# Optimization experiments

Measured on AMD Instinct MI355X. Metric: run time of the kernel, lower is better.

Reference implementation:

```python
"""Bidirectional hybrid encoder trunk: DEPTH layers, each with parallel head groups
(bidirectional chunked gated DeltaNet | bidirectional Hawk RG-LRU) sharing one combined
input projection and one output projection, followed by a ConvGLU channel mixer and a
Gemma-3n style gated per-layer input embedding, then a final RMSNorm.
Inputs: x (BATCH, SEQ, D_MODEL), p (DEPTH, BATCH, SEQ, PLE_DIM), weights stacked over DEPTH.
Output: (BATCH, SEQ, D_MODEL).
"""
import math
import jax, jax.numpy as jnp
from jax import lax


D_MODEL = 1024
BATCH = 32
SEQ = 2048
DEPTH = 4

D_MIX = D_MODEL
DN_HEADS = 4
DN_HEAD_DIM = 128
DN_WIDTH = DN_HEADS * DN_HEAD_DIM
LRU_WIDTH = D_MIX - DN_WIDTH
LRU_BLOCKS = 8
LRU_BLOCK = LRU_WIDTH // LRU_BLOCKS
LRU_C = 8.0
SHORT_CONV = 4
SHORT_CONV_LEFT = 2
FFN_CONV = 3
FFN_CONV_LEFT = 1
D_FF = 2816
PLE_DIM = 256
CHUNK = 64
EPS = 1e-6

Q_OFF = 0
K_OFF = DN_WIDTH
V_OFF = 2 * DN_WIDTH
Z_OFF = 3 * DN_WIDTH
BETA_OFF = 4 * DN_WIDTH
ALPHA_OFF = BETA_OFF + 2 * DN_HEADS
LX_OFF = ALPHA_OFF + 2 * DN_HEADS
LG_OFF = LX_OFF + LRU_WIDTH
IN_COLS = LG_OFF + LRU_WIDTH


def rmsnorm(x, g):
    x32 = x.astype(jnp.float32)
    y = x32 * lax.rsqrt(jnp.mean(x32 * x32, axis=-1, keepdims=True) + EPS)
    return (y * g.astype(jnp.float32)).astype(x.dtype)


def l2norm(x):
    x32 = x.astype(jnp.float32)
    return (x32 * lax.rsqrt(jnp.sum(x32 * x32, axis=-1, keepdims=True) + EPS)).astype(x.dtype)


def dwconv(x, w, left):
    k = w.shape[0]
    s = x.shape[1]
    xp = jnp.pad(x, ((0, 0), (left, k - 1 - left), (0, 0)))
    out = xp[:, 0:s] * w[0]
    for j in range(1, k):
        out = out + xp[:, j:j + s] * w[j]
    return out


def flip(t):
    return jnp.flip(t, axis=1)


def gated_delta_chunked(q, k, v, g, beta):
    B, S, H, Dk = q.shape
    Dv = v.shape[-1]
    N = S // CHUNK
    f32 = jnp.float32

    def chunks(t):
        t = t.astype(f32).reshape((B, N, CHUNK) + t.shape[2:])
        return jnp.moveaxis(t, 3, 1)

    qc = chunks(q) * (Dk ** -0.5)
    kc, vc, gc, bc = chunks(k), chunks(v), chunks(g), chunks(beta)
    gcum = jnp.cumsum(gc, axis=-1)
    idx = jnp.arange(CHUNK)
    incl = idx[:, None] >= idx[None, :]
    strict = idx[:, None] > idx[None, :]
    decay = jnp.exp(jnp.where(incl, gcum[..., :, None] - gcum[..., None, :], -jnp.inf))
    kb = kc * bc[..., None]
    a_mat = jnp.where(strict, jnp.einsum('bhnid,bhnjd->bhnij', kb, kc) * decay, 0.0)
    rhs = jnp.concatenate([vc * bc[..., None], kb * jnp.exp(gcum)[..., None]], axis=-1)
    sol = lax.linalg.triangular_solve(a_mat, rhs, left_side=True, lower=True, unit_diagonal=True)
    u, w = sol[..., :Dv], sol[..., Dv:]
    attn = jnp.einsum('bhnid,bhnjd->bhnij', qc, kc) * decay
    glast = gcum[..., -1:]
    q_dec = qc * jnp.exp(gcum)[..., None]
    k_dec = kc * jnp.exp(glast - gcum)[..., None]
    cdec = jnp.exp(glast[..., 0])
    xs = tuple(jnp.moveaxis(t, 2, 0) for t in (q_dec, k_dec, w, u, attn, cdec))

    def step(state, inp):
        qd, kd, wi, ui, ai, cd = inp
        v_new = ui - jnp.einsum('bhcd,bhde->bhce', wi, state)
        o = jnp.einsum('bhcd,bhde->bhce', qd, state) + jnp.einsum('bhij,bhje->bhie', ai, v_new)
        state = state * cd[..., None, None] + jnp.einsum('bhcd,bhce->bhde', kd, v_new)
        return state, o

    state0 = jnp.zeros((B, H, Dk, Dv), f32)
    _, o = lax.scan(step, state0, xs)
    o = jnp.transpose(o, (1, 0, 3, 2, 4)).reshape(B, S, H, Dv)
    return o.astype(v.dtype)


def rglru(x, wa, ba, wx, bx, lam):
    B, S, W = x.shape
    xr = x.reshape(B, S, LRU_BLOCKS, LRU_BLOCK)
    r = jax.nn.sigmoid(jnp.einsum('bsnc,ncd->bsnd', xr, wa).reshape(B, S, W) + ba)
    ig = jax.nn.sigmoid(jnp.einsum('bsnc,ncd->bsnd', xr, wx).reshape(B, S, W) + bx)
    log_a = -LRU_C * r.astype(jnp.float32) * jax.nn.softplus(-lam.astype(jnp.float32))
    a = jnp.exp(log_a)
    b = jnp.sqrt(-jnp.expm1(2.0 * log_a)) * (ig * x).astype(jnp.float32)

    def combine(e1, e2):
        a1, b1 = e1
        a2, b2 = e2
        return a1 * a2, a2 * b1 + b2

    _, h = lax.associative_scan(combine, (a, b), axis=1)
    return h.astype(x.dtype)


def setup_inputs(seed: int = 0) -> dict:
    key = jax.random.key(seed)
    ks = iter(jax.random.split(key, 32))
    f32 = jnp.float32

    def nrm(shape, scale):
        return scale * jax.random.normal(next(ks), shape, f32)

    def gain(shape):
        return 1.0 + nrm(shape, 0.02)

    L, H = DEPTH, DN_HEADS
    x = nrm((BATCH, SEQ, D_MODEL), 1.0)
    p = nrm((DEPTH, BATCH, SEQ, PLE_DIM), 1.0)
    norm1_g = gain((L, D_MODEL))
    w_in = nrm((L, D_MODEL, IN_COLS), D_MODEL ** -0.5)
    dn_conv_w = nrm((L, SHORT_CONV, 3 * DN_WIDTH), SHORT_CONV ** -0.5)
    dn_a_log = jnp.log(jax.random.uniform(next(ks), (L, 2, H), f32, 1.0, 16.0))
    dt = jnp.exp(jax.random.uniform(next(ks), (L, 2, H), f32, math.log(1e-3), math.log(1e-1)))
    dn_dt_bias = dt + jnp.log(-jnp.expm1(-dt))
    dn_norm_g = gain((L, DN_HEAD_DIM))
    lru_conv_w = nrm((L, SHORT_CONV, LRU_WIDTH), SHORT_CONV ** -0.5)
    lru_conv_b = nrm((L, LRU_WIDTH), 0.02)
    lru_wa = nrm((L, 2, LRU_BLOCKS, LRU_BLOCK, LRU_BLOCK), LRU_BLOCK ** -0.5)
    lru_ba = nrm((L, 2, LRU_WIDTH), 0.02)
    lru_wx = nrm((L, 2, LRU_BLOCKS, LRU_BLOCK, LRU_BLOCK), LRU_BLOCK ** -0.5)
    lru_bx = nrm((L, 2, LRU_WIDTH), 0.02)
    a0 = jax.random.uniform(next(ks), (L, 2, LRU_WIDTH), f32, 0.9, 0.999) ** (1.0 / LRU_C)
    lru_lambda = jnp.log(a0) - jnp.log1p(-a0)
    lru_norm_g = gain((L, LRU_WIDTH))
    w_out = nrm((L, D_MIX, D_MODEL), D_MIX ** -0.5)
    norm2_g = gain((L, D_MODEL))
    ffn_wg = nrm((L, D_MODEL, D_FF), D_MODEL ** -0.5)
    ffn_wu = nrm((L, D_MODEL, D_FF), D_MODEL ** -0.5)
    ffn_conv_w = nrm((L, FFN_CONV, D_FF), FFN_CONV ** -0.5)
    ffn_conv_b = nrm((L, D_FF), 0.02)
    ffn_wd = nrm((L, D_FF, D_MODEL), D_FF ** -0.5)
    ple_norm_g = gain((L, D_MODEL))
    ple_wg = nrm((L, D_MODEL, D_MODEL), D_MODEL ** -0.5)
    ple_bg = nrm((L, D_MODEL), 0.02)
    ple_wp = nrm((L, PLE_DIM, D_MODEL), PLE_DIM ** -0.5)
    final_g = gain((D_MODEL,))
    return {'x': x, 'p': p, 'norm1_g': norm1_g, 'w_in': w_in, 'dn_conv_w': dn_conv_w,
            'dn_a_log': dn_a_log, 'dn_dt_bias': dn_dt_bias, 'dn_norm_g': dn_norm_g,
            'lru_conv_w': lru_conv_w, 'lru_conv_b': lru_conv_b, 'lru_wa': lru_wa, 'lru_ba': lru_ba,
            'lru_wx': lru_wx, 'lru_bx': lru_bx, 'lru_lambda': lru_lambda, 'lru_norm_g': lru_norm_g,
            'w_out': w_out, 'norm2_g': norm2_g, 'ffn_wg': ffn_wg, 'ffn_wu': ffn_wu,
            'ffn_conv_w': ffn_conv_w, 'ffn_conv_b': ffn_conv_b, 'ffn_wd': ffn_wd,
            'ple_norm_g': ple_norm_g, 'ple_wg': ple_wg, 'ple_bg': ple_bg, 'ple_wp': ple_wp,
            'final_g': final_g}


def reference(x, p, norm1_g, w_in, dn_conv_w, dn_a_log, dn_dt_bias, dn_norm_g,
              lru_conv_w, lru_conv_b, lru_wa, lru_ba, lru_wx, lru_bx, lru_lambda, lru_norm_g,
              w_out, norm2_g, ffn_wg, ffn_wu, ffn_conv_w, ffn_conv_b, ffn_wd,
              ple_norm_g, ple_wg, ple_bg, ple_wp, final_g):
    B, S, _ = x.shape
    H, Dh = DN_HEADS, DN_HEAD_DIM
    r = x
    for i in range(DEPTH):
        h = rmsnorm(r, norm1_g[i])
        proj = h @ w_in[i]
        qkv = jax.nn.silu(dwconv(proj[..., Q_OFF:Z_OFF], dn_conv_w[i], SHORT_CONV_LEFT))
        q = l2norm(qkv[..., Q_OFF:K_OFF].reshape(B, S, H, Dh))
        k = l2norm(qkv[..., K_OFF:V_OFF].reshape(B, S, H, Dh))
        v = qkv[..., V_OFF:Z_OFF].reshape(B, S, H, Dh)
        z = proj[..., Z_OFF:BETA_OFF].reshape(B, S, H, Dh)
        beta = jax.nn.sigmoid(proj[..., BETA_OFF:ALPHA_OFF].reshape(B, S, 2, H))
        alpha = proj[..., ALPHA_OFF:LX_OFF].reshape(B, S, 2, H).astype(jnp.float32)
        g = -jnp.exp(dn_a_log[i].astype(jnp.float32)) * jax.nn.softplus(alpha + dn_dt_bias[i].astype(jnp.float32))
        o_f = gated_delta_chunked(q, k, v, g[:, :, 0], beta[:, :, 0])
        o_b = flip(gated_delta_chunked(flip(q), flip(k), flip(v), flip(g[:, :, 1]), flip(beta[:, :, 1])))
        dn_out = (rmsnorm(o_f + o_b, dn_norm_g[i]) * jax.nn.silu(z)).reshape(B, S, DN_WIDTH)
        xc = dwconv(proj[..., LX_OFF:LG_OFF], lru_conv_w[i], SHORT_CONV_LEFT) + lru_conv_b[i]
        h_f = rglru(xc, lru_wa[i, 0], lru_ba[i, 0], lru_wx[i, 0], lru_bx[i, 0], lru_lambda[i, 0])
        h_b = flip(rglru(flip(xc), lru_wa[i, 1], lru_ba[i, 1], lru_wx[i, 1], lru_bx[i, 1], lru_lambda[i, 1]))
        lru_out = rmsnorm(jax.nn.gelu(proj[..., LG_OFF:IN_COLS]) * (h_f + h_b), lru_norm_g[i])
        r = r + jnp.concatenate([dn_out, lru_out], axis=-1) @ w_out[i]
        h2 = rmsnorm(r, norm2_g[i])
        gate = dwconv(h2 @ ffn_wg[i], ffn_conv_w[i], FFN_CONV_LEFT) + ffn_conv_b[i]
        r = r + (jax.nn.gelu(gate) * (h2 @ ffn_wu[i])) @ ffn_wd[i]
        pg = jax.nn.sigmoid(rmsnorm(r, ple_norm_g[i]) @ ple_wg[i] + ple_bg[i])
        r = r + pg * (p[i] @ ple_wp[i])
    return rmsnorm(r, final_g)
```

## Files before the change

### kernel.hip

```cpp
#include <hip/hip_runtime.h>
#include <hip/hip_cooperative_groups.h>
#include <cstdio>
#include <cstdint>
namespace cg = cooperative_groups;

#define LAS __attribute__((address_space(3)))
typedef unsigned short bf16_t;
typedef short bf16x8 __attribute__((ext_vector_type(8)));
typedef short s16x4 __attribute__((ext_vector_type(4)));
typedef float f32x2 __attribute__((ext_vector_type(2)));
typedef float f32x4 __attribute__((ext_vector_type(4)));
typedef float f32x16 __attribute__((ext_vector_type(16)));
typedef unsigned u32x4 __attribute__((ext_vector_type(4)));
typedef unsigned u32x2 __attribute__((ext_vector_type(2)));
typedef __bf16 bfx2_t __attribute__((ext_vector_type(2)));

constexpr int M_TOK = 65536, DM = 1024, SEQ = 2048, NB = 32, NL = 4;
constexpr int FF = 2816, PLE = 256, INC = 3088;
constexpr float EPS = 1e-6f;

constexpr size_t MiB = 1u << 20;
constexpr size_t WS_SS = 0;
constexpr size_t WS_WIN = 4 * MiB;
constexpr size_t WS_WOUT = WS_WIN + 26 * MiB;
// ... 22 lines not shown

__device__ __forceinline__ unsigned pk2(float lo, float hi) { f32x2 v = {lo, hi}; bfx2_t b = __builtin_convertvector(v, bfx2_t); return __builtin_bit_cast(unsigned, b); }
__device__ __forceinline__ u32x2 pk4(f32x4 v) { u32x2 r; r.x = pk2(v[0], v[1]); r.y = pk2(v[2], v[3]); return r; }
__device__ __forceinline__ float bflo(unsigned w) { return __uint_as_float(w << 16); }
__device__ __forceinline__ float bfhi(unsigned w) { return __uint_as_float(w & 0xffff0000u); }
__device__ __forceinline__ float bf2f(unsigned short b) { return __uint_as_float((unsigned)b << 16); }
__device__ __forceinline__ float fexp(float x) { return __builtin_amdgcn_exp2f(x * 1.4426950408889634f); }
__device__ __forceinline__ float sigm(float x) { return __builtin_amdgcn_rcpf(1.0f + fexp(-x)); }
__device__ __forceinline__ float gelu_t(float x) { const float u = 1.5957691216057308f * (x + 0.044715f * x * x * x); return x * __builtin_amdgcn_rcpf(1.0f + fexp(-u)); }
__device__ __forceinline__ float softplus_f(float x) { return x > 20.f ? x : log1pf(expf(x)); }
__device__ __forceinline__ int swz128(int row, int col) { return row * 256 + ((((col >> 3) ^ (row & 15)) << 4) | ((col & 7) << 1)); }
__device__ __forceinline__ int swz64(int row, int col) { return row * 128 + ((((col >> 3) ^ (row & 7)) << 4) | ((col & 7) << 1)); }
__device__ __forceinline__ int crow(int r, int hi) { return (r & 3) + 8 * (r >> 2) + 4 * hi; }
#define MFMA16(a, b, c) __builtin_amdgcn_mfma_f32_16x16x32_bf16((a), (b), (c), 0, 0, 0)
#define MFMA32(a, b, c) __builtin_amdgcn_mfma_f32_32x32x16_bf16((a), (b), (c), 0, 0, 0)
__device__ __forceinline__ float rs_of(const float* ssp, int row) { const f32x4* p = (const f32x4*)(ssp + (size_t)row * 16); const f32x4 a = p[0], b = p[1], c = p[2], d = p[3];
    const float s = (((a[0] + a[1]) + (a[2] + a[3])) + ((b[0] + b[1]) + (b[2] + b[3]))) + (((c[0] + c[1]) + (c[2] + c[3])) + ((d[0] + d[1]) + (d[2] + d[3]))); return rsqrtf(s * (1.0f / 1024.0f) + EPS); }
#define LDS_FENCE() asm volatile("s_waitcnt lgkmcnt(0)" ::: "memory")

namespace pg8 {
#define PG8_LAS __attribute__((address_space(3)))
typedef unsigned short bf16_t;
typedef short bf16x8 __attribute__((ext_vector_type(8)));
typedef float f32x4 __attribute__((ext_vector_type(4)));
typedef unsigned u32x4 __attribute__((ext_vector_type(4)));
constexpr int BM = 256, BK = 64, HALF = 128, HTB = HALF * BK * 2  , STAGE_BYTES = 8 * HTB, NXCD = 8, WGM = 8;

__host__ __device__ __forceinline__ int lds_byte(int r, int c) { const int st = (r >> 4) * 2 + (c >> 5), rr = r & 15, cc = c & 31, ob = rr * 64 + cc * 2; return st * 1024 + (ob ^ (((ob >> 9) & 1) << 5)); }
__host__ __device__ __forceinline__ void stage_rc(int b, int& R, int& C) { const int st = b / 1024, sb = b % 1024, swz = sb ^ (((sb >> 9) & 1) << 5); R = (st >> 1) * 16 + swz / 64; C = (st & 1) * 32 + (swz % 64) / 2; }
__host__ __device__ __forceinline__ int perm32(int rho) { const int n = rho >> 4, i = rho & 15; return 8 * (i >> 2) + 4 * n + (i & 3); }

struct Unit { int pm, pn; };
// ... 124 lines not shown
#undef PG8_SB
#undef PG8_STAGE
#undef PG8_LDA
#undef PG8_LDB
#undef PG8_MMA
#undef PG8_WAIT_V
#undef PG8_WAIT_L
#undef PG8_BAR
#undef PG8_SCHED
}
}

using pg8::Unit;
struct EpiStore {
    static constexpr bool PERM = true, AFTER_DRAIN = false;
    const float* ss; bf16_t* base0; int ld0; bf16_t* base1; int ld1; int t1; float* gates; int t2;
    __device__ __forceinline__ void operator()(const f32x4 (&acc)[2][2][4][2], const Unit& u, int wr, int wc, int fr, int fq) const {
        const int row0 = u.pm * 256 + wr * 64 + fr; const int pn = u.pn;
        if (pn >= t2) {
            if (wc == 0 && fq < 2) {
#pragma unroll
                for (int ai = 0; ai < 2; ++ai)
#pragma unroll
                    for (int m = 0; m < 4; ++m) { const int row = row0 + ai * 128 + m * 16; const float s = ss ? rs_of(ss, row) : 1.f;
                        float* gp = gates + (size_t)row * 16 + 8 * fq; *(f32x4*)gp = acc[ai][0][m][0] * s; *(f32x4*)(gp + 4) = acc[ai][0][m][1] * s; }
            }
            return;
        }
        bf16_t* base; int ld, colt;
        if (pn >= t1) { base = base1; ld = ld1; colt = (pn - t1) * 256; } else { base = base0; ld = ld0; colt = pn * 256; }
        const int col0 = colt + wc * 32 + 8 * fq;
#pragma unroll
        for (int ai = 0; ai < 2; ++ai)
#pragma unroll
            for (int m = 0; m < 4; ++m) { const int row = row0 + ai * 128 + m * 16; const float s = ss ? rs_of(ss, row) : 1.f;
                bf16_t* rowp = base + (size_t)row * ld + col0;
#pragma unroll
                for (int bj = 0; bj < 2; ++bj) { const f32x4 v0 = acc[ai][bj][m][0] * s, v1 = acc[ai][bj][m][1] * s;
                    u32x4 w; w.x = pk2(v0[0], v0[1]); w.y = pk2(v0[2], v0[3]); w.z = pk2(v1[0], v1[1]); w.w = pk2(v1[2], v1[3]);
                    *(u32x4*)(rowp + bj * 128) = w; } }
    }
};

template <int MODE> struct EpiResid {
    static constexpr bool PERM = true, AFTER_DRAIN = false;
    const float* rin; float* rout; bf16_t* rb; float* ss_out; const float* ss_in; const float* bias; const bf16_t* pp;
    __device__ __forceinline__ void operator()(const f32x4 (&acc)[2][2][4][2], const Unit& u, int wr, int wc, int fr, int fq) const {
        const int row0 = u.pm * 256 + wr * 64 + fr; const int col0 = u.pn * 256 + wc * 32 + 8 * fq;
#pragma unroll
        for (int ai = 0; ai < 2; ++ai)
#pragma unroll
            for (int m = 0; m < 4; ++m) { const int row = row0 + ai * 128 + m * 16; float sq = 0.f;
                float sin_ = 1.f; if (MODE == 1) sin_ = rs_of(ss_in, row);
#pragma unroll
                for (int bj = 0; bj < 2; ++bj) { const size_t off = (size_t)row * 1024 + col0 + bj * 128;
                    f32x4 r0 = *(const f32x4*)(rin + off), r1 = *(const f32x4*)(rin + off + 4);
                    f32x4 a0 = acc[ai][bj][m][0], a1 = acc[ai][bj][m][1];
                    if (MODE == 1) { const f32x4 b0 = *(const f32x4*)(bias + col0 + bj * 128), b1 = *(const f32x4*)(bias + col0 + bj * 128 + 4);
                        const u32x4 pw = *(const u32x4*)(pp + off);
                        a0[0] = sigm(a0[0] * sin_ + b0[0]) * bflo(pw.x); a0[1] = sigm(a0[1] * sin_ + b0[1]) * bfhi(pw.x);
                        a0[2] = sigm(a0[2] * sin_ + b0[2]) * bflo(pw.y); a0[3] = sigm(a0[3] * sin_ + b0[3]) * bfhi(pw.y);
                        a1[0] = sigm(a1[0] * sin_ + b1[0]) * bflo(pw.z); a1[1] = sigm(a1[1] * sin_ + b1[1]) * bfhi(pw.z);
                        a1[2] = sigm(a1[2] * sin_ + b1[2]) * bflo(pw.w); a1[3] = sigm(a1[3] * sin_ + b1[3]) * bfhi(pw.w); }
                    r0 += a0; r1 += a1;
                    *(f32x4*)(rout + off) = r0; *(f32x4*)(rout + off + 4) = r1;
                    u32x4 w; w.x = pk2(r0[0], r0[1]); w.y = pk2(r0[2], r0[3]); w.z = pk2(r1[0], r1[1]); w.w = pk2(r1[2], r1[3]);
                    *(u32x4*)(rb + off) = w;
                    sq += (r0[0] * r0[0] + r0[1] * r0[1]) + (r0[2] * r0[2] + r0[3] * r0[3]) + (r1[0] * r1[0] + r1[1] * r1[1]) + (r1[2] * r1[2] + r1[3] * r1[3]); }
                sq += __shfl_xor(sq, 16); sq += __shfl_xor(sq, 32);
                if (fq == 0) ss_out[(size_t)row * 16 + u.pn * 4 + wc] = sq; }
    }
};

struct EpiGlu {
    static constexpr bool PERM = true, AFTER_DRAIN = false;
    const float* ss; const bf16_t* G; const float* cw; const float* cb; bf16_t* act;
    __device__ __forceinline__ void operator()(const f32x4 (&acc)[2][2][4][2], const Unit& u, int wr, int wc, int fr, int fq) const {
        const int row0 = u.pm * 256 + wr * 64 + fr; const int col0 = u.pn * 256 + wc * 32 + 8 * fq;
#pragma unroll
        for (int bj = 0; bj < 2; ++bj) { const int c = col0 + bj * 128;
            const f32x4 w0a = *(const f32x4*)(cw + c), w0b = *(const f32x4*)(cw + c + 4), w1a = *(const f32x4*)(cw + FF + c), w1b = *(const f32x4*)(cw + FF + c + 4);
            const f32x4 w2a = *(const f32x4*)(cw + 2 * FF + c), w2b = *(const f32x4*)(cw + 2 * FF + c + 4), bba = *(const f32x4*)(cb + c), bbb = *(const f32x4*)(cb + c + 4);
#pragma unroll
            for (int ai = 0; ai < 2; ++ai)
#pragma unroll
                for (int m = 0; m < 4; ++m) { const int row = row0 + ai * 128 + m * 16; const int t = row & (SEQ - 1);
                    const float s = rs_of(ss, row);
                    const bf16_t* gp = G + (size_t)row * FF + c;
                    const u32x4 gm = *(const u32x4*)gp; u32x4 gl = {0u, 0u, 0u, 0u}, gn = {0u, 0u, 0u, 0u};
                    if (t > 0) gl = *(const u32x4*)(gp - FF);
                    if (t < SEQ - 1) gn = *(const u32x4*)(gp + FF);
                    f32x4 ga, gb;
                    ga[0] = w0a[0] * bflo(gl.x) + w1a[0] * bflo(gm.x) + w2a[0] * bflo(gn.x) + bba[0];
                    ga[1] = w0a[1] * bfhi(gl.x) + w1a[1] * bfhi(gm.x) + w2a[1] * bfhi(gn.x) + bba[1];
                    ga[2] = w0a[2] * bflo(gl.y) + w1a[2] * bflo(gm.y) + w2a[2] * bflo(gn.y) + bba[2];
                    ga[3] = w0a[3] * bfhi(gl.y) + w1a[3] * bfhi(gm.y) + w2a[3] * bfhi(gn.y) + bba[3];
                    gb[0] = w0b[0] * bflo(gl.z) + w1b[0] * bflo(gm.z) + w2b[0] * bflo(gn.z) + bbb[0];
                    gb[1] = w0b[1] * bfhi(gl.z) + w1b[1] * bfhi(gm.z) + w2b[1] * bfhi(gn.z) + bbb[1];
                    gb[2] = w0b[2] * bflo(gl.w) + w1b[2] * bflo(gm.w) + w2b[2] * bflo(gn.w) + bbb[2];
                    gb[3] = w0b[3] * bfhi(gl.w) + w1b[3] * bfhi(gm.w) + w2b[3] * bfhi(gn.w) + bbb[3];
                    const f32x4 a0 = acc[ai][bj][m][0] * s, a1 = acc[ai][bj][m][1] * s;
                    u32x4 w; w.x = pk2(gelu_t(ga[0]) * a0[0], gelu_t(ga[1]) * a0[1]); w.y = pk2(gelu_t(ga[2]) * a0[2], gelu_t(ga[3]) * a0[3]);
                    w.z = pk2(gelu_t(gb[0]) * a1[0], gelu_t(gb[1]) * a1[1]); w.w = pk2(gelu_t(gb[2]) * a1[2], gelu_t(gb[3]) * a1[3]);
                    *(u32x4*)(act + (size_t)row * FF + c) = w; } }
    }
};

struct Params { const float* in[28]; float* out; unsigned char* ws; };
typedef LAS unsigned* PT;
__device__ __forceinline__ const float* pin(PT t, int k) { const unsigned lo = __builtin_amdgcn_readfirstlane(t[2 * k]), hi = __builtin_amdgcn_readfirstlane(t[2 * k + 1]); return (const float*)(((unsigned long long)hi << 32) | lo); }
__device__ __forceinline__ float* pout(PT t) { return (float*)pin(t, 28); }
__device__ __forceinline__ unsigned char* pws(PT t) { return (unsigned char*)pin(t, 29); }
enum { I_X = 0, I_P, I_N1G, I_WIN, I_DNCW, I_ALOG, I_DTB, I_DNG, I_LCW, I_LCB, I_LWA, I_LBA, I_LWX, I_LBX, I_LAM, I_LNG, I_WOUT, I_N2G, I_FWG, I_FWU, I_FCW, I_FCB, I_FWD, I_PNG, I_PWG, I_PBG, I_PWP, I_FING };

template <class RM>
__device__ __forceinline__ void tr_item(const float* W, int K, int N, bf16_t* WT, int ldt, const float* gk, const RM& rm, LAS float* scr, int item, int lane) {
    const int nblk = (N + 31) >> 5, kb = item / nblk, nb = item % nblk, k0 = 64 * kb, n0 = 32 * nb;
#pragma unroll 8
    for (int i = 0; i < 32; ++i) { const int kk = 2 * i + (lane >> 5), n = n0 + (lane & 31);
// ... 8 lines not shown
        if (dst >= 0) *(u32x4*)(WT + (size_t)dst * ldt + k0 + 8 * c) = o; }
    LDS_FENCE();
}
struct RmId { __device__ __forceinline__ int operator()(int n) const { return n; } };
struct RmIn { __device__ __forceinline__ int operator()(int n) const {
    if (n < 1536) return n;
    if (n < 2048) return 2304 + (n - 1536);
    if (n < 2064) return 2048 + (n - 2048);
    if (n < 2576) return 1536 + (n - 2064);
    return 2816 + (n - 2576);
} };

__device__ __forceinline__ void prologue(PT pt, LAS unsigned char* lds, int gw, int NGW, int lane, int wave) {
    asm volatile("" : "+v"(lane));
    unsigned char* ws = pws(pt);
    for (int l = 0; l < NL; ++l) { u32x4* z = (u32x4*)((bf16_t*)(ws + WS_WIN) + ((size_t)l * 3328 + 2064) * 1024); const int n4 = 240 * 1024 / 8;
        for (int i = gw * 64 + lane; i < n4; i += NGW * 64) z[i] = (u32x4){0u, 0u, 0u, 0u}; }
    LAS float* scr = (LAS float*)(lds + wave * 16384);
    constexpr int I_IN = 16 * 97, I_OUT = 16 * 32, I_G = 16 * 88, I_D = 44 * 32, I_PG = 16 * 32, I_PP = 4 * 32, I_LA = 32;
    constexpr int PER_L = I_IN + I_OUT + 2 * I_G + I_D + I_PG + I_PP + 2 * I_LA;
    for (int it = gw; it < NL * PER_L; it += NGW) {
        const int l = it / PER_L; int r = it % PER_L;
        if (r < I_IN) { tr_item(pin(pt, I_WIN) + (size_t)l * DM * INC, DM, INC, (bf16_t*)(ws + WS_WIN) + (size_t)l * 3328 * 1024, 1024, pin(pt, I_N1G) + l * DM, RmIn(), scr, r, lane); continue; } r -= I_IN;
        if (r < I_OUT) { tr_item(pin(pt, I_WOUT) + (size_t)l * DM * DM, DM, DM, (bf16_t*)(ws + WS_WOUT) + (size_t)l * DM * DM, 1024, nullptr, RmId(), scr, r, lane); continue; } r -= I_OUT;
        if (r < I_G) { tr_item(pin(pt, I_FWG) + (size_t)l * DM * FF, DM, FF, (bf16_t*)(ws + WS_WG) + (size_t)l * FF * DM, 1024, pin(pt, I_N2G) + l * DM, RmId(), scr, r, lane); continue; } r -= I_G;
        if (r < I_G) { tr_item(pin(pt, I_FWU) + (size_t)l * DM * FF, DM, FF, (bf16_t*)(ws + WS_WU) + (size_t)l * FF * DM, 1024, pin(pt, I_N2G) + l * DM, RmId(), scr, r, lane); continue; } r -= I_G;
        if (r < I_D) { tr_item(pin(pt, I_FWD) + (size_t)l * FF * DM, FF, DM, (bf16_t*)(ws + WS_WD) + (size_t)l * DM * FF, FF, nullptr, RmId(), scr, r, lane); continue; } r -= I_D;
        if (r < I_PG) { tr_item(pin(pt, I_PWG) + (size_t)l * DM * DM, DM, DM, (bf16_t*)(ws + WS_WPG) + (size_t)l * DM * DM, 1024, pin(pt, I_PNG) + l * DM, RmId(), scr, r, lane); continue; } r -= I_PG;
        if (r < I_PP) { tr_item(pin(pt, I_PWP) + (size_t)l * PLE * DM, PLE, DM, (bf16_t*)(ws + WS_WP) + (size_t)l * DM * PLE, PLE, nullptr, RmId(), scr, r, lane); continue; } r -= I_PP;
        { const int gate = r / I_LA; r %= I_LA; const int mat = r >> 1, sub = r & 1;
          const float* src = pin(pt, gate ? I_LWX : I_LWA) + ((size_t)l * 16 + mat) * 4096;
          bf16_t* dst = (bf16_t*)(ws + WS_WAT) + (((size_t)l * 16 + mat) * 2 + gate) * 4096;
          tr_item(src, 64, 64, dst, 64, nullptr, RmId(), scr, sub, lane); }
    }
    const float* x = pin(pt, I_X); bf16_t* rb = (bf16_t*)(ws + WS_RB); float* ss0 = (float*)(ws + WS_SSP);
    for (int m = gw; m < M_TOK; m += NGW) { const f32x4* xr = (const f32x4*)(x + (size_t)m * DM) + lane; u32x2* o = (u32x2*)(rb + (size_t)m * DM) + lane; float s = 0.f;
#pragma unroll
        for (int j = 0; j < 4; ++j) { const f32x4 v = xr[64 * j]; s += (v[0] * v[0] + v[1] * v[1]) + (v[2] * v[2] + v[3] * v[3]); o[64 * j] = pk4(v); }
#pragma unroll
        for (int o2 = 1; o2 < 64; o2 <<= 1) s += __shfl_xor(s, o2);
        if (lane < 16) ss0[(size_t)m * 16 + lane] = lane == 0 ? s : 0.f; }
}

__device__ __forceinline__ void lru_wave(PT pt, LAS unsigned char* wl, int wi, int layer, int lane) {
    asm volatile("" : "+v"(lane));
    unsigned char* ws = pws(pt);
    const int dq = wi & 3, n = (wi >> 2) & 7, dir = (wi >> 5) & 1, b = wi >> 6;
    const int fr = lane & 15, fq = lane >> 4;
    LAS unsigned char* XC = wl; LAS float* CW = (LAS float*)(wl + 2048);
#pragma unroll
    for (int tap = 0; tap < 4; ++tap) CW[tap * 64 + lane] = pin(pt, I_LCW)[((size_t)layer * 4 + tap) * 512 + 64 * n + lane];
    CW[256 + lane] = pin(pt, I_LCB)[(size_t)layer * 512 + 64 * n + lane];
    const bf16_t* wbase = (const bf16_t*)(ws + WS_WAT) + ((((size_t)layer * 2 + dir) * 8 + n) * 2) * 4096;
    bf16x8 Ba[2], Bx[2];
#pragma unroll
    for (int ks = 0; ks < 2; ++ks) { Ba[ks] = *(const bf16x8*)(wbase + (16 * dq + fr) * 64 + 32 * ks + 8 * fq); Bx[ks] = *(const bf16x8*)(wbase + 4096 + (16 * dq + fr) * 64 + 32 * ks + 8 * fq); }
// ... 267 lines not shown
#pragma unroll
        for (int e = 0; e < 8; ++e) { const float dgv = e < 4 ? dg0[e & 3] : dg1[e & 3]; v[e] = v[e] * r1 * dgv * (zz[e] * sigm(zz[e])); y[e] = gelu_t(gg[e]) * hh[e]; s2 += y[e] * y[e]; }
#pragma unroll
        for (int o2 = 1; o2 < 64; o2 <<= 1) s2 += __shfl_xor(s2, o2);
        const float r2 = rsqrtf(s2 * (1.0f / 512.0f) + EPS);
#pragma unroll
        for (int e = 0; e < 8; ++e) { const float lgv = e < 4 ? lg0[e & 3] : lg1[e & 3]; y[e] = y[e] * r2 * lgv; }
        u32x4 w1, w2; w1.x = pk2(v[0], v[1]); w1.y = pk2(v[2], v[3]); w1.z = pk2(v[4], v[5]); w1.w = pk2(v[6], v[7]);
        w2.x = pk2(y[0], y[1]); w2.y = pk2(y[2], y[3]); w2.z = pk2(y[4], y[5]); w2.w = pk2(y[6], y[7]);
        *(u32x4*)(amix + (size_t)m * 1024 + 8 * lane) = w1; *(u32x4*)(amix + (size_t)m * 1024 + 512 + 8 * lane) = w2; }
}

#ifndef PHMASK
#define PHMASK 0xFFFF
#endif
#define PH(k) if ((PHMASK >> (k)) & 1)
#define RB_ ((bf16_t*)(pws(pt) + WS_RB))
#define RBN_ ((bf16_t*)(pws(pt) + WS_ACT))
#define SS_(k) ((float*)(pws(pt) + WS_SSP) + (size_t)((k) % 3) * M_TOK * 16)
__global__ void __launch_bounds__(512, 2) fwd_kernel(Params P) {
    extern __shared__ __attribute__((aligned(16))) unsigned char lds_raw[];
    LAS unsigned char* lds = (LAS unsigned char*)lds_raw;
    cg::grid_group grid = cg::this_grid();
    const int tid = threadIdx.x, lane = tid & 63, wave = __builtin_amdgcn_readfirstlane(tid >> 6);
    const int G = gridDim.x, bx = blockIdx.x; const int gw = bx * 8 + wave, NGW = G * 8;
    PT pt = (PT)(lds + LDS_BYTES - 256);
    if (tid == 0) {
#pragma unroll
        for (int i = 0; i < 28; ++i) { const unsigned long long v = (unsigned long long)P.in[i]; pt[2 * i] = (unsigned)v; pt[2 * i + 1] = (unsigned)(v >> 32); }
        { const unsigned long long v = (unsigned long long)P.out; pt[56] = (unsigned)v; pt[57] = (unsigned)(v >> 32); }
        { const unsigned long long v = (unsigned long long)P.ws; pt[58] = (unsigned)v; pt[59] = (unsigned)(v >> 32); }
    }
    __syncthreads();

    PH(0) prologue(pt, lds, gw, NGW, lane, wave);
    __syncthreads();
    grid.sync();

#pragma unroll 1
    for (int layer = 0; layer < NL; ++layer) {
        PH(1) { pg8::Gemm g{layer == 0 ? RB_ : RBN_, (const bf16_t*)(pws(pt) + WS_WIN) + (size_t)layer * 3328 * 1024, M_TOK, 2304, 1024}; pg8::StaticOrder S; S.init(M_TOK, 2304, G, bx);
          EpiStore E{SS_(0), (bf16_t*)(pws(pt) + WS_PQKV), 1536, (bf16_t*)(pws(pt) + WS_PLX), 512, 6, (float*)(pws(pt) + WS_GATES), 8};
          pg8::gemm_phase<EpiStore, pg8::StaticOrder, true, true>(lds, g, S, E);
          const f32x4* ps = (const f32x4*)(pin(pt, I_P) + (size_t)layer * M_TOK * PLE); u32x2* pd = (u32x2*)(pws(pt) + WS_PB);
          for (size_t i = (size_t)bx * 512 + tid; i < (size_t)M_TOK * PLE / 4; i += (size_t)G * 512) pd[i] = pk4(ps[i]);
          if (layer > 0) { const u32x4* cs = (const u32x4*)RBN_; u32x4* cd = (u32x4*)RB_;
              for (size_t i = (size_t)bx * 512 + tid; i < (size_t)M_TOK * DM / 8; i += (size_t)G * 512) cd[i] = cs[i]; } }
        __syncthreads(); grid.sync();
        PH(2) for (int wi = gw; wi < 2048; wi += NGW) lru_wave(pt, lds + wave * 16384, wi, layer, lane);
        PH(3) for (int it = bx; it < 4096; it += G) dp_item(pt, lds, it, layer, tid, lane, wave);
        __syncthreads(); grid.sync();
        PH(4) for (int it = bx; it < 256; it += G) dr_item(pt, lds, it, tid, lane, wave);
        __syncthreads();
        PH(5) { pg8::Gemm g{RB_, (const bf16_t*)(pws(pt) + WS_WIN) + ((size_t)layer * 3328 + 2304) * 1024, M_TOK, 1024, 1024}; pg8::StaticOrder S; S.init(M_TOK, 1024, G, bx);
          EpiStore E{SS_(0), (bf16_t*)(pws(pt) + WS_PZ), 512, (bf16_t*)(pws(pt) + WS_PLG), 512, 2, nullptr, 99};
          pg8::gemm_phase<EpiStore, pg8::StaticOrder, true, true>(lds, g, S, E); }
        __syncthreads(); grid.sync();
        PH(6) m2_rows(pt, layer, gw, NGW, lane);
        __syncthreads(); grid.sync();
        PH(7) { pg8::Gemm g{(const bf16_t*)(pws(pt) + WS_AMIX), (const bf16_t*)(pws(pt) + WS_WOUT) + (size_t)layer * DM * DM, M_TOK, 1024, 1024}; pg8::StaticOrder S; S.init(M_TOK, 1024, G, bx);
          EpiResid<0> E{layer == 0 ? pin(pt, I_X) : pout(pt), pout(pt), RB_, SS_(1), nullptr, nullptr, nullptr};
          pg8::gemm_phase<EpiResid<0>, pg8::StaticOrder, true, true>(lds, g, S, E); }
        __syncthreads(); grid.sync();
        PH(8) { pg8::Gemm g{RB_, (const bf16_t*)(pws(pt) + WS_WG) + (size_t)layer * FF * DM, M_TOK, FF, 1024}; pg8::StaticOrder S; S.init(M_TOK, FF, G, bx);
          EpiStore E{SS_(1), (bf16_t*)(pws(pt) + WS_G), FF, nullptr, 0, 99, nullptr, 99};
          pg8::gemm_phase<EpiStore, pg8::StaticOrder, true, true>(lds, g, S, E); }
        __syncthreads(); grid.sync();
        PH(9) { pg8::Gemm g{RB_, (const bf16_t*)(pws(pt) + WS_WU) + (size_t)layer * FF * DM, M_TOK, FF, 1024}; pg8::StaticOrder S; S.init(M_TOK, FF, G, bx);
          EpiGlu E{SS_(1), (const bf16_t*)(pws(pt) + WS_G), pin(pt, I_FCW) + (size_t)layer * 3 * FF, pin(pt, I_FCB) + (size_t)layer * FF, (bf16_t*)(pws(pt) + WS_ACT)};
          pg8::gemm_phase<EpiGlu, pg8::StaticOrder, true, true>(lds, g, S, E); }
        __syncthreads(); grid.sync();
        PH(10) { pg8::Gemm g{(const bf16_t*)(pws(pt) + WS_ACT), (const bf16_t*)(pws(pt) + WS_WD) + (size_t)layer * DM * FF, M_TOK, 1024, FF}; pg8::StaticOrder S; S.init(M_TOK, 1024, G, bx);
          EpiResid<0> E{pout(pt), pout(pt), RB_, SS_(2), nullptr, nullptr, nullptr};
          pg8::gemm_phase<EpiResid<0>, pg8::StaticOrder, true, true>(lds, g, S, E); }
        __syncthreads();
        PH(11) { pg8::Gemm g{(const bf16_t*)(pws(pt) + WS_PB), (const bf16_t*)(pws(pt) + WS_WP) + (size_t)layer * DM * PLE, M_TOK, 1024, PLE}; pg8::StaticOrder S; S.init(M_TOK, 1024, G, bx);
          EpiStore E{nullptr, (bf16_t*)(pws(pt) + WS_PP), 1024, nullptr, 0, 99, nullptr, 99};
          pg8::gemm_phase<EpiStore, pg8::StaticOrder, true, true>(lds, g, S, E); }
        __syncthreads(); grid.sync();
        PH(12) { pg8::Gemm g{RB_, (const bf16_t*)(pws(pt) + WS_WPG) + (size_t)layer * DM * DM, M_TOK, 1024, 1024}; pg8::StaticOrder S; S.init(M_TOK, 1024, G, bx);
          EpiResid<1> E{pout(pt), pout(pt), RBN_, SS_(0), SS_(2), pin(pt, I_PBG) + (size_t)layer * DM, (const bf16_t*)(pws(pt) + WS_PP)};
          pg8::gemm_phase<EpiResid<1>, pg8::StaticOrder, true, true>(lds, g, S, E); }
        __syncthreads(); grid.sync();
    }
    { const float* ssF = SS_(0); const f32x4* fg = (const f32x4*)pin(pt, I_FING) + lane;
      for (int m = gw; m < M_TOK; m += NGW) { const float s = rs_of(ssF, m); f32x4* xr = (f32x4*)(pout(pt) + (size_t)m * DM) + lane;
#pragma unroll
          for (int j = 0; j < 4; ++j) xr[64 * j] = xr[64 * j] * s * fg[64 * j]; } }
}

extern "C" void kernel_launch(void* const* d_in, const int* in_sizes, int n_in, void* d_out, int out_size, void* d_ws, size_t ws_size, hipStream_t stream) {
    static int grid = 0;
    if (grid == 0) {
        if (n_in != 28 || ws_size < WS_END) { fprintf(stderr, "kernel_launch: unexpected n_in %d or workspace %zu < %zu\n", n_in, ws_size, (size_t)WS_END); grid = -1; return; }
        int dev = 0, cus = 0, per_cu = 0;
        hipGetDevice(&dev); hipDeviceGetAttribute(&cus, hipDeviceAttributeMultiprocessorCount, dev);
        if (hipFuncSetAttribute((const void*)fwd_kernel, hipFuncAttributeMaxDynamicSharedMemorySize, LDS_BYTES) != hipSuccess) fprintf(stderr, "kernel_launch: hipFuncSetAttribute failed\n");
        if (hipOccupancyMaxActiveBlocksPerMultiprocessor(&per_cu, (const void*)fwd_kernel, 512, LDS_BYTES) != hipSuccess || per_cu < 1) { fprintf(stderr, "kernel_launch: occupancy query says %d\n", per_cu); per_cu = 1; }
        (void)hipGetLastError();
        grid = cus * per_cu; if (grid > 256) grid = 256;
// ... 10 lines not shown
```

Measured before the change: 15.05 ms.

## Accumulate row sum-of-squares via fixed-point u64 atomics and batch epilogue loads

Replaces the per-row 16-slot float partial sum-of-squares buffer with a single u64 fixed-point accumulator per row, updated with atomicAdd. Each layer/phase now gets its own buffer, zeroed once in the prologue, instead of a rotating set of three. The residual and GLU epilogues also issue their global loads for several rows together before computing, to increase memory-level parallelism. The atomics and the fixed-point scaling add contention and possible precision or overflow limits in exchange for fewer loads per RMS lookup.

```diff
diff --git a/kernel.hip b/kernel.hip
--- a/kernel.hip
+++ b/kernel.hip
@@ -60,8 +60,9 @@
 __device__ __forceinline__ int crow(int r, int hi) { return (r & 3) + 8 * (r >> 2) + 4 * hi; }
 #define MFMA16(a, b, c) __builtin_amdgcn_mfma_f32_16x16x32_bf16((a), (b), (c), 0, 0, 0)
 #define MFMA32(a, b, c) __builtin_amdgcn_mfma_f32_32x32x16_bf16((a), (b), (c), 0, 0, 0)
-__device__ __forceinline__ float rs_of(const float* ssp, int row) { const f32x4* p = (const f32x4*)(ssp + (size_t)row * 16); const f32x4 a = p[0], b = p[1], c = p[2], d = p[3];
-    const float s = (((a[0] + a[1]) + (a[2] + a[3])) + ((b[0] + b[1]) + (b[2] + b[3]))) + (((c[0] + c[1]) + (c[2] + c[3])) + ((d[0] + d[1]) + (d[2] + d[3]))); return rsqrtf(s * (1.0f / 1024.0f) + EPS); }
+typedef unsigned long long u64;
+__device__ __forceinline__ u64 ss_fix(float s) { return (u64)(s * 1048576.0f + 0.5f); }
+__device__ __forceinline__ float rs_of(const u64* ss, int row) { return rsqrtf((float)ss[row] * (1.0f / (1048576.0f * 1024.0f)) + EPS); }
 #define LDS_FENCE() asm volatile("s_waitcnt lgkmcnt(0)" ::: "memory")
 
 namespace pg8 {
@@ -216,7 +217,7 @@
 using pg8::Unit;
 struct EpiStore {
     static constexpr bool PERM = true, AFTER_DRAIN = false;
-    const float* ss; bf16_t* base0; int ld0; bf16_t* base1; int ld1; int t1; float* gates; int t2;
+    const u64* ss; bf16_t* base0; int ld0; bf16_t* base1; int ld1; int t1; float* gates; int t2;
     __device__ __forceinline__ void operator()(const f32x4 (&acc)[2][2][4][2], const Unit& u, int wr, int wc, int fr, int fq) const {
         const int row0 = u.pm * 256 + wr * 64 + fr; const int pn = u.pn;
         if (pn >= t2) {
@@ -244,39 +245,75 @@
     }
 };
 
+#ifndef RES_BM
+#define RES_BM 4
+#endif
+#ifndef RES1_BM
+#define RES1_BM 2
+#endif
 template <int MODE> struct EpiResid {
     static constexpr bool PERM = true, AFTER_DRAIN = false;
-    const float* rin; float* rout; bf16_t* rb; float* ss_out; const float* ss_in; const float* bias; const bf16_t* pp;
+    const float* rin; float* rout; bf16_t* rb; u64* ss_out; const u64* ss_in; const float* bias; const bf16_t* pp;
     __device__ __forceinline__ void operator()(const f32x4 (&acc)[2][2][4][2], const Unit& u, int wr, int wc, int fr, int fq) const {
         const int row0 = u.pm * 256 + wr * 64 + fr; const int col0 = u.pn * 256 + wc * 32 + 8 * fq;
 #pragma unroll
-        for (int ai = 0; ai < 2; ++ai)
-#pragma unroll
-            for (int m = 0; m < 4; ++m) { const int row = row0 + ai * 128 + m * 16; float sq = 0.f;
-                float sin_ = 1.f; if (MODE == 1) sin_ = rs_of(ss_in, row);
-#pragma unroll
-                for (int bj = 0; bj < 2; ++bj) { const size_t off = (size_t)row * 1024 + col0 + bj * 128;
-                    f32x4 r0 = *(const f32x4*)(rin + off), r1 = *(const f32x4*)(rin + off + 4);
-                    f32x4 a0 = acc[ai][bj][m][0], a1 = acc[ai][bj][m][1];
-                    if (MODE == 1) { const f32x4 b0 = *(const f32x4*)(bias + col0 + bj * 128), b1 = *(const f32x4*)(bias + col0 + bj * 128 + 4);
-                        const u32x4 pw = *(const u32x4*)(pp + off);
-                        a0[0] = sigm(a0[0] * sin_ + b0[0]) * bflo(pw.x); a0[1] = sigm(a0[1] * sin_ + b0[1]) * bfhi(pw.x);
-                        a0[2] = sigm(a0[2] * sin_ + b0[2]) * bflo(pw.y); a0[3] = sigm(a0[3] * sin_ + b0[3]) * bfhi(pw.y);
-                        a1[0] = sigm(a1[0] * sin_ + b1[0]) * bflo(pw.z); a1[1] = sigm(a1[1] * sin_ + b1[1]) * bfhi(pw.z);
-                        a1[2] = sigm(a1[2] * sin_ + b1[2]) * bflo(pw.w); a1[3] = sigm(a1[3] * sin_ + b1[3]) * bfhi(pw.w); }
-                    r0 += a0; r1 += a1;
-                    *(f32x4*)(rout + off) = r0; *(f32x4*)(rout + off + 4) = r1;
-                    u32x4 w; w.x = pk2(r0[0], r0[1]); w.y = pk2(r0[2], r0[3]); w.z = pk2(r1[0], r1[1]); w.w = pk2(r1[2], r1[3]);
-                    *(u32x4*)(rb + off) = w;
-                    sq += (r0[0] * r0[0] + r0[1] * r0[1]) + (r0[2] * r0[2] + r0[3] * r0[3]) + (r1[0] * r1[0] + r1[1] * r1[1]) + (r1[2] * r1[2] + r1[3] * r1[3]); }
-                sq += __shfl_xor(sq, 16); sq += __shfl_xor(sq, 32);
-                if (fq == 0) ss_out[(size_t)row * 16 + u.pn * 4 + wc] = sq; }
+        for (int ai = 0; ai < 2; ++ai) {
+            float sq[4] = {0.f, 0.f, 0.f, 0.f};
+            if (MODE == 0) {
+#pragma unroll
+                for (int mh = 0; mh < 4; mh += RES_BM) {
+                f32x4 pre[RES_BM][2][2];
+#pragma unroll
+                for (int m = 0; m < RES_BM; ++m)
+#pragma unroll
+                    for (int bj = 0; bj < 2; ++bj) { const size_t off = (size_t)(row0 + ai * 128 + (mh + m) * 16) * 1024 + col0 + bj * 128; pre[m][bj][0] = *(const f32x4*)(rin + off); pre[m][bj][1] = *(const f32x4*)(rin + off + 4); }
+#pragma unroll
+                for (int m = 0; m < RES_BM; ++m)
+#pragma unroll
+                    for (int bj = 0; bj < 2; ++bj) { const size_t off = (size_t)(row0 + ai * 128 + (mh + m) * 16) * 1024 + col0 + bj * 128;
+                        const f32x4 r0 = pre[m][bj][0] + acc[ai][bj][mh + m][0], r1 = pre[m][bj][1] + acc[ai][bj][mh + m][1];
+                        *(f32x4*)(rout + off) = r0; *(f32x4*)(rout + off + 4) = r1;
+                        u32x4 w; w.x = pk2(r0[0], r0[1]); w.y = pk2(r0[2], r0[3]); w.z = pk2(r1[0], r1[1]); w.w = pk2(r1[2], r1[3]);
+                        *(u32x4*)(rb + off) = w;
+                        sq[mh + m] += (r0[0] * r0[0] + r0[1] * r0[1]) + (r0[2] * r0[2] + r0[3] * r0[3]) + (r1[0] * r1[0] + r1[1] * r1[1]) + (r1[2] * r1[2] + r1[3] * r1[3]); }
+                }
+            } else {
+                float sin_[4];
+#pragma unroll
+                for (int m = 0; m < 4; ++m) sin_[m] = rs_of(ss_in, row0 + ai * 128 + m * 16);
+#pragma unroll
+                for (int bj = 0; bj < 2; ++bj) { const f32x4 b0 = *(const f32x4*)(bias + col0 + bj * 128), b1 = *(const f32x4*)(bias + col0 + bj * 128 + 4);
+#pragma unroll
+                    for (int mh = 0; mh < 4; mh += RES1_BM) {
+                    f32x4 pre[RES1_BM][2]; u32x4 pw[RES1_BM];
+#pragma unroll
+                    for (int m = 0; m < RES1_BM; ++m) { const size_t off = (size_t)(row0 + ai * 128 + (mh + m) * 16) * 1024 + col0 + bj * 128; pre[m][0] = *(const f32x4*)(rin + off); pre[m][1] = *(const f32x4*)(rin + off + 4); pw[m] = *(const u32x4*)(pp + off); }
+#pragma unroll
+                    for (int m = 0; m < RES1_BM; ++m) { const size_t off = (size_t)(row0 + ai * 128 + (mh + m) * 16) * 1024 + col0 + bj * 128; const float si = sin_[mh + m];
+                        f32x4 a0 = acc[ai][bj][mh + m][0], a1 = acc[ai][bj][mh + m][1];
+                        a0[0] = sigm(a0[0] * si + b0[0]) * bflo(pw[m].x); a0[1] = sigm(a0[1] * si + b0[1]) * bfhi(pw[m].x);
+                        a0[2] = sigm(a0[2] * si + b0[2]) * bflo(pw[m].y); a0[3] = sigm(a0[3] * si + b0[3]) * bfhi(pw[m].y);
+                        a1[0] = sigm(a1[0] * si + b1[0]) * bflo(pw[m].z); a1[1] = sigm(a1[1] * si + b1[1]) * bfhi(pw[m].z);
+                        a1[2] = sigm(a1[2] * si + b1[2]) * bflo(pw[m].w); a1[3] = sigm(a1[3] * si + b1[3]) * bfhi(pw[m].w);
+                        const f32x4 r0 = pre[m][0] + a0, r1 = pre[m][1] + a1;
+                        *(f32x4*)(rout + off) = r0; *(f32x4*)(rout + off + 4) = r1;
+                        u32x4 w; w.x = pk2(r0[0], r0[1]); w.y = pk2(r0[2], r0[3]); w.z = pk2(r1[0], r1[1]); w.w = pk2(r1[2], r1[3]);
+                        *(u32x4*)(rb + off) = w;
+                        sq[mh + m] += (r0[0] * r0[0] + r0[1] * r0[1]) + (r0[2] * r0[2] + r0[3] * r0[3]) + (r1[0] * r1[0] + r1[1] * r1[1]) + (r1[2] * r1[2] + r1[3] * r1[3]); } } }
+            }
+#pragma unroll
+            for (int m = 0; m < 4; ++m) { float q = sq[m]; q += __shfl_xor(q, 16); q += __shfl_xor(q, 32);
+                if (fq == 0) atomicAdd(ss_out + (row0 + ai * 128 + m * 16), ss_fix(q)); }
+        }
     }
 };
 
+#ifndef GLU_BM
+#define GLU_BM 2
+#endif
 struct EpiGlu {
     static constexpr bool PERM = true, AFTER_DRAIN = false;
-    const float* ss; const bf16_t* G; const float* cw; const float* cb; bf16_t* act;
+    const u64* ss; const bf16_t* G; const float* cw; const float* cb; bf16_t* act;
     __device__ __forceinline__ void operator()(const f32x4 (&acc)[2][2][4][2], const Unit& u, int wr, int wc, int fr, int fq) const {
         const int row0 = u.pm * 256 + wr * 64 + fr; const int col0 = u.pn * 256 + wc * 32 + 8 * fq;
 #pragma unroll
@@ -286,12 +323,16 @@
 #pragma unroll
             for (int ai = 0; ai < 2; ++ai)
 #pragma unroll
-                for (int m = 0; m < 4; ++m) { const int row = row0 + ai * 128 + m * 16; const int t = row & (SEQ - 1);
-                    const float s = rs_of(ss, row);
-                    const bf16_t* gp = G + (size_t)row * FF + c;
-                    const u32x4 gm = *(const u32x4*)gp; u32x4 gl = {0u, 0u, 0u, 0u}, gn = {0u, 0u, 0u, 0u};
-                    if (t > 0) gl = *(const u32x4*)(gp - FF);
-                    if (t < SEQ - 1) gn = *(const u32x4*)(gp + FF);
+            for (int mh = 0; mh < 4; mh += GLU_BM) {
+                u32x4 gmv[GLU_BM], glv[GLU_BM], gnv[GLU_BM]; float sv[GLU_BM];
+#pragma unroll
+                for (int m = 0; m < GLU_BM; ++m) { const int row = row0 + ai * 128 + (mh + m) * 16; const int t = row & (SEQ - 1); const bf16_t* gp = G + (size_t)row * FF + c;
+                    gmv[m] = *(const u32x4*)gp; glv[m] = (u32x4){0u, 0u, 0u, 0u}; gnv[m] = (u32x4){0u, 0u, 0u, 0u};
+                    if (t > 0) glv[m] = *(const u32x4*)(gp - FF);
+                    if (t < SEQ - 1) gnv[m] = *(const u32x4*)(gp + FF);
+                    sv[m] = rs_of(ss, row); }
+#pragma unroll
+                for (int m = 0; m < GLU_BM; ++m) { const int row = row0 + ai * 128 + (mh + m) * 16; const float s = sv[m]; const u32x4 gm = gmv[m], gl = glv[m], gn = gnv[m];
                     f32x4 ga, gb;
                     ga[0] = w0a[0] * bflo(gl.x) + w1a[0] * bflo(gm.x) + w2a[0] * bflo(gn.x) + bba[0];
                     ga[1] = w0a[1] * bfhi(gl.x) + w1a[1] * bfhi(gm.x) + w2a[1] * bfhi(gn.x) + bba[1];
@@ -301,10 +342,10 @@
                     gb[1] = w0b[1] * bfhi(gl.z) + w1b[1] * bfhi(gm.z) + w2b[1] * bfhi(gn.z) + bbb[1];
                     gb[2] = w0b[2] * bflo(gl.w) + w1b[2] * bflo(gm.w) + w2b[2] * bflo(gn.w) + bbb[2];
                     gb[3] = w0b[3] * bfhi(gl.w) + w1b[3] * bfhi(gm.w) + w2b[3] * bfhi(gn.w) + bbb[3];
-                    const f32x4 a0 = acc[ai][bj][m][0] * s, a1 = acc[ai][bj][m][1] * s;
+                    const f32x4 a0 = acc[ai][bj][mh + m][0] * s, a1 = acc[ai][bj][mh + m][1] * s;
                     u32x4 w; w.x = pk2(gelu_t(ga[0]) * a0[0], gelu_t(ga[1]) * a0[1]); w.y = pk2(gelu_t(ga[2]) * a0[2], gelu_t(ga[3]) * a0[3]);
                     w.z = pk2(gelu_t(gb[0]) * a1[0], gelu_t(gb[1]) * a1[1]); w.w = pk2(gelu_t(gb[2]) * a1[2], gelu_t(gb[3]) * a1[3]);
-                    *(u32x4*)(act + (size_t)row * FF + c) = w; } }
+                    *(u32x4*)(act + (size_t)row * FF + c) = w; } } }
     }
 };
 
@@ -343,6 +384,8 @@
 __device__ __forceinline__ void prologue(PT pt, LAS unsigned char* lds, int gw, int NGW, int lane, int wave) {
     asm volatile("" : "+v"(lane));
     unsigned char* ws = pws(pt);
+    { u32x4* z = (u32x4*)((u64*)(ws + WS_SSP) + M_TOK); const size_t n4 = (size_t)12 * M_TOK / 2;
+      for (size_t i = (size_t)gw * 64 + lane; i < n4; i += (size_t)NGW * 64) z[i] = (u32x4){0u, 0u, 0u, 0u}; }
     for (int l = 0; l < NL; ++l) { u32x4* z = (u32x4*)((bf16_t*)(ws + WS_WIN) + ((size_t)l * 3328 + 2064) * 1024); const int n4 = 240 * 1024 / 8;
         for (int i = gw * 64 + lane; i < n4; i += NGW * 64) z[i] = (u32x4){0u, 0u, 0u, 0u}; }
     LAS float* scr = (LAS float*)(lds + wave * 16384);
@@ -362,13 +405,13 @@
           bf16_t* dst = (bf16_t*)(ws + WS_WAT) + (((size_t)l * 16 + mat) * 2 + gate) * 4096;
           tr_item(src, 64, 64, dst, 64, nullptr, RmId(), scr, sub, lane); }
     }
-    const float* x = pin(pt, I_X); bf16_t* rb = (bf16_t*)(ws + WS_RB); float* ss0 = (float*)(ws + WS_SSP);
+    const float* x = pin(pt, I_X); bf16_t* rb = (bf16_t*)(ws + WS_RB); u64* ss0 = (u64*)(ws + WS_SSP);
     for (int m = gw; m < M_TOK; m += NGW) { const f32x4* xr = (const f32x4*)(x + (size_t)m * DM) + lane; u32x2* o = (u32x2*)(rb + (size_t)m * DM) + lane; float s = 0.f;
 #pragma unroll
         for (int j = 0; j < 4; ++j) { const f32x4 v = xr[64 * j]; s += (v[0] * v[0] + v[1] * v[1]) + (v[2] * v[2] + v[3] * v[3]); o[64 * j] = pk4(v); }
 #pragma unroll
         for (int o2 = 1; o2 < 64; o2 <<= 1) s += __shfl_xor(s, o2);
-        if (lane < 16) ss0[(size_t)m * 16 + lane] = lane == 0 ? s : 0.f; }
+        if (lane == 0) ss0[m] = ss_fix(s); }
 }
 
 __device__ __forceinline__ void lru_wave(PT pt, LAS unsigned char* wl, int wi, int layer, int lane) {
@@ -666,10 +709,13 @@
 #ifndef PHMASK
 #define PHMASK 0xFFFF
 #endif
-#define PH(k) if ((PHMASK >> (k)) & 1)
+#ifndef DUPMASK
+#define DUPMASK 0
+#endif
+#define PH(k) _Pragma("unroll 1") for (int rep_ = 0; rep_ < ((((PHMASK >> (k)) & 1) ? 1 : 0) + (((DUPMASK >> (k)) & 1) ? 1 : 0)); ++rep_)
 #define RB_ ((bf16_t*)(pws(pt) + WS_RB))
 #define RBN_ ((bf16_t*)(pws(pt) + WS_ACT))
-#define SS_(k) ((float*)(pws(pt) + WS_SSP) + (size_t)((k) % 3) * M_TOK * 16)
+#define SS_(k) ((u64*)(pws(pt) + WS_SSP) + (size_t)(k) * M_TOK)
 __global__ void __launch_bounds__(512, 2) fwd_kernel(Params P) {
     extern __shared__ __attribute__((aligned(16))) unsigned char lds_raw[];
     LAS unsigned char* lds = (LAS unsigned char*)lds_raw;
@@ -692,12 +738,13 @@
 #pragma unroll 1
     for (int layer = 0; layer < NL; ++layer) {
         PH(1) { pg8::Gemm g{layer == 0 ? RB_ : RBN_, (const bf16_t*)(pws(pt) + WS_WIN) + (size_t)layer * 3328 * 1024, M_TOK, 2304, 1024}; pg8::StaticOrder S; S.init(M_TOK, 2304, G, bx);
-          EpiStore E{SS_(0), (bf16_t*)(pws(pt) + WS_PQKV), 1536, (bf16_t*)(pws(pt) + WS_PLX), 512, 6, (float*)(pws(pt) + WS_GATES), 8};
+          EpiStore E{SS_(3 * layer), (bf16_t*)(pws(pt) + WS_PQKV), 1536, (bf16_t*)(pws(pt) + WS_PLX), 512, 6, (float*)(pws(pt) + WS_GATES), 8};
           pg8::gemm_phase<EpiStore, pg8::StaticOrder, true, true>(lds, g, S, E);
+          int tl = tid; asm volatile("" : "+v"(tl));
           const f32x4* ps = (const f32x4*)(pin(pt, I_P) + (size_t)layer * M_TOK * PLE); u32x2* pd = (u32x2*)(pws(pt) + WS_PB);
-          for (size_t i = (size_t)bx * 512 + tid; i < (size_t)M_TOK * PLE / 4; i += (size_t)G * 512) pd[i] = pk4(ps[i]);
+          for (size_t i = (size_t)bx * 512 + tl; i < (size_t)M_TOK * PLE / 4; i += (size_t)G * 512) pd[i] = pk4(ps[i]);
           if (layer > 0) { const u32x4* cs = (const u32x4*)RBN_; u32x4* cd = (u32x4*)RB_;
-              for (size_t i = (size_t)bx * 512 + tid; i < (size_t)M_TOK * DM / 8; i += (size_t)G * 512) cd[i] = cs[i]; } }
+              for (size_t i = (size_t)bx * 512 + tl; i < (size_t)M_TOK * DM / 8; i += (size_t)G * 512) cd[i] = cs[i]; } }
         __syncthreads(); grid.sync();
         PH(2) for (int wi = gw; wi < 2048; wi += NGW) lru_wave(pt, lds + wave * 16384, wi, layer, lane);
         PH(3) for (int it = bx; it < 4096; it += G) dp_item(pt, lds, it, layer, tid, lane, wave);
@@ -705,25 +752,25 @@
         PH(4) for (int it = bx; it < 256; it += G) dr_item(pt, lds, it, tid, lane, wave);
         __syncthreads();
         PH(5) { pg8::Gemm g{RB_, (const bf16_t*)(pws(pt) + WS_WIN) + ((size_t)layer * 3328 + 2304) * 1024, M_TOK, 1024, 1024}; pg8::StaticOrder S; S.init(M_TOK, 1024, G, bx);
-          EpiStore E{SS_(0), (bf16_t*)(pws(pt) + WS_PZ), 512, (bf16_t*)(pws(pt) + WS_PLG), 512, 2, nullptr, 99};
+          EpiStore E{SS_(3 * layer), (bf16_t*)(pws(pt) + WS_PZ), 512, (bf16_t*)(pws(pt) + WS_PLG), 512, 2, nullptr, 99};
           pg8::gemm_phase<EpiStore, pg8::StaticOrder, true, true>(lds, g, S, E); }
         __syncthreads(); grid.sync();
         PH(6) m2_rows(pt, layer, gw, NGW, lane);
         __syncthreads(); grid.sync();
         PH(7) { pg8::Gemm g{(const bf16_t*)(pws(pt) + WS_AMIX), (const bf16_t*)(pws(pt) + WS_WOUT) + (size_t)layer * DM * DM, M_TOK, 1024, 1024}; pg8::StaticOrder S; S.init(M_TOK, 1024, G, bx);
-          EpiResid<0> E{layer == 0 ? pin(pt, I_X) : pout(pt), pout(pt), RB_, SS_(1), nullptr, nullptr, nullptr};
+          EpiResid<0> E{layer == 0 ? pin(pt, I_X) : pout(pt), pout(pt), RB_, SS_(3 * layer + 1), nullptr, nullptr, nullptr};
           pg8::gemm_phase<EpiResid<0>, pg8::StaticOrder, true, true>(lds, g, S, E); }
         __syncthreads(); grid.sync();
         PH(8) { pg8::Gemm g{RB_, (const bf16_t*)(pws(pt) + WS_WG) + (size_t)layer * FF * DM, M_TOK, FF, 1024}; pg8::StaticOrder S; S.init(M_TOK, FF, G, bx);
-          EpiStore E{SS_(1), (bf16_t*)(pws(pt) + WS_G), FF, nullptr, 0, 99, nullptr, 99};
+          EpiStore E{SS_(3 * layer + 1), (bf16_t*)(pws(pt) + WS_G), FF, nullptr, 0, 99, nullptr, 99};
           pg8::gemm_phase<EpiStore, pg8::StaticOrder, true, true>(lds, g, S, E); }
         __syncthreads(); grid.sync();
         PH(9) { pg8::Gemm g{RB_, (const bf16_t*)(pws(pt) + WS_WU) + (size_t)layer * FF * DM, M_TOK, FF, 1024}; pg8::StaticOrder S; S.init(M_TOK, FF, G, bx);
-          EpiGlu E{SS_(1), (const bf16_t*)(pws(pt) + WS_G), pin(pt, I_FCW) + (size_t)layer * 3 * FF, pin(pt, I_FCB) + (size_t)layer * FF, (bf16_t*)(pws(pt) + WS_ACT)};
+          EpiGlu E{SS_(3 * layer + 1), (const bf16_t*)(pws(pt) + WS_G), pin(pt, I_FCW) + (size_t)layer * 3 * FF, pin(pt, I_FCB) + (size_t)layer * FF, (bf16_t*)(pws(pt) + WS_ACT)};
           pg8::gemm_phase<EpiGlu, pg8::StaticOrder, true, true>(lds, g, S, E); }
         __syncthreads(); grid.sync();
         PH(10) { pg8::Gemm g{(const bf16_t*)(pws(pt) + WS_ACT), (const bf16_t*)(pws(pt) + WS_WD) + (size_t)layer * DM * FF, M_TOK, 1024, FF}; pg8::StaticOrder S; S.init(M_TOK, 1024, G, bx);
-          EpiResid<0> E{pout(pt), pout(pt), RB_, SS_(2), nullptr, nullptr, nullptr};
+          EpiResid<0> E{pout(pt), pout(pt), RB_, SS_(3 * layer + 2), nullptr, nullptr, nullptr};
           pg8::gemm_phase<EpiResid<0>, pg8::StaticOrder, true, true>(lds, g, S, E); }
         __syncthreads();
         PH(11) { pg8::Gemm g{(const bf16_t*)(pws(pt) + WS_PB), (const bf16_t*)(pws(pt) + WS_WP) + (size_t)layer * DM * PLE, M_TOK, 1024, PLE}; pg8::StaticOrder S; S.init(M_TOK, 1024, G, bx);
@@ -731,11 +778,11 @@
           pg8::gemm_phase<EpiStore, pg8::StaticOrder, true, true>(lds, g, S, E); }
         __syncthreads(); grid.sync();
         PH(12) { pg8::Gemm g{RB_, (const bf16_t*)(pws(pt) + WS_WPG) + (size_t)layer * DM * DM, M_TOK, 1024, 1024}; pg8::StaticOrder S; S.init(M_TOK, 1024, G, bx);
-          EpiResid<1> E{pout(pt), pout(pt), RBN_, SS_(0), SS_(2), pin(pt, I_PBG) + (size_t)layer * DM, (const bf16_t*)(pws(pt) + WS_PP)};
+          EpiResid<1> E{pout(pt), pout(pt), RBN_, SS_(3 * layer + 3), SS_(3 * layer + 2), pin(pt, I_PBG) + (size_t)layer * DM, (const bf16_t*)(pws(pt) + WS_PP)};
           pg8::gemm_phase<EpiResid<1>, pg8::StaticOrder, true, true>(lds, g, S, E); }
         __syncthreads(); grid.sync();
     }
-    { const float* ssF = SS_(0); const f32x4* fg = (const f32x4*)pin(pt, I_FING) + lane;
+    { const u64* ssF = SS_(12); const f32x4* fg = (const f32x4*)pin(pt, I_FING) + lane;
       for (int m = gw; m < M_TOK; m += NGW) { const float s = rs_of(ssF, m); f32x4* xr = (f32x4*)(pout(pt) + (size_t)m * DM) + lane;
 #pragma unroll
           for (int j = 0; j < 4; ++j) xr[64 * j] = xr[64 * j] * s * fg[64 * j]; } }
```

Result: faster. 14.51 ms (-3.6%).
